# Kernel optimization log

Hardware: AMD Instinct MI355X
Metric: run time of the kernel (lower is better)

Reference implementation:

```python
"""Hybrid diffusion / flow-matching backbone layer over latent tokens with a context prefix.

Each layer is a single pre-RMSNorm, adaLN-modulated mixer sub-layer. Two token mixers run in
parallel on the same modulated input: (A) multi-head latent attention (low-rank compressed
q and kv, decoupled shared rotary key using 2-D axial rotary positions) and (B) 2-D
neighbourhood attention over the latent grid with a learned per-head relative-position bias.
Both draw their inputs from ONE combined input projection; each branch has a Mamba-style
SiLU gate path, is projected to D_MODEL, and the branches are merged by per-channel sigmoid
gates followed by one output projection. Context tokens pass through the same weights
(modulated by c_ctx), read only context; latent queries attend to their latent keys plus all
context keys in one softmax.

Inputs: x (BATCH, SEQ, D_MODEL), c (BATCH, D_MODEL), ctx (BATCH, CTX_LEN, D_MODEL),
        c_ctx (D_MODEL,), plus per-layer weights with a leading DEPTH axis.
Output: (BATCH, SEQ, D_MODEL) latent stream after the final RMSNorm.
"""
import jax, jax.numpy as jnp
from jax import lax
import numpy as np

D_MODEL = 1024
BATCH = 4
SEQ = 4096
DEPTH = 1

GRID_W = 64
CTX_LEN = 256
MLA_HEADS = 8
MLA_NOPE = 64
MLA_ROPE = 32
MLA_V = 64
Q_LORA = 256
KV_LORA = 128
MLA_WIDTH = MLA_HEADS * MLA_V
NA_HEADS = 8
NA_DIM = 64
NA_KR = 8
NA_KC = 16
NA_WIDTH = NA_HEADS * NA_DIM

ROPE_THETA = 10000.0
Q_BLOCK = 128
EPS = 1e-6

KV_SPLITS = (KV_LORA, MLA_ROPE, NA_WIDTH, NA_WIDTH)
Q_SPLITS = (Q_LORA, MLA_WIDTH, NA_WIDTH, NA_WIDTH, D_MODEL, D_MODEL)
KV_COLS = KV_LORA + MLA_ROPE + 2 * NA_WIDTH
IN_WIDTH = KV_COLS + Q_LORA + MLA_WIDTH + 2 * NA_WIDTH + 2 * D_MODEL


def rmsnorm(x, g):
    xf = x.astype(jnp.float32)
    y = xf * lax.rsqrt(jnp.mean(xf * xf, axis=-1, keepdims=True) + EPS)
    return (y * g.astype(jnp.float32)).astype(x.dtype)


def split_cols(p, sizes):
    idx = np.cumsum(np.array(sizes))[:-1].tolist()
    return jnp.split(p, idx, axis=-1)


def heads(t, n):
    b, s, _ = t.shape
    return t.reshape(b, s, n, -1)


def rope_1d(x, pos):
    half = x.shape[-1] // 2
    freqs = ROPE_THETA ** (-jnp.arange(half, dtype=jnp.float32) / half)
    ang = pos.astype(jnp.float32)[:, None] * freqs[None, :]
    cos = jnp.cos(ang)[None, :, None, :]
    sin = jnp.sin(ang)[None, :, None, :]
    x1 = x[..., :half].astype(jnp.float32)
    x2 = x[..., half:].astype(jnp.float32)
    out = jnp.concatenate([x1 * cos - x2 * sin, x2 * cos + x1 * sin], axis=-1)
    return out.astype(x.dtype)


def rope_2d(x, rows, cols):
    d = x.shape[-1] // 2
    return jnp.concatenate([rope_1d(x[..., :d], rows), rope_1d(x[..., d:], cols)], axis=-1)


def mla_q(cq, g_cq, w_uq):
    b, s, _ = cq.shape
    q = (rmsnorm(cq, g_cq) @ w_uq).reshape(b, s, MLA_HEADS, MLA_NOPE + MLA_ROPE)
    return q[..., :MLA_NOPE], q[..., MLA_NOPE:]


def mla_kv(ckv, g_ckv, w_ukv):
    b, s, _ = ckv.shape
    kv = (rmsnorm(ckv, g_ckv) @ w_ukv).reshape(b, s, MLA_HEADS, MLA_NOPE + MLA_V)
    return kv[..., :MLA_NOPE], kv[..., MLA_NOPE:]


def block_attention(q, k, v, scale):
    b, s, h, dk = q.shape
    dv = v.shape[-1]
    nb = s // Q_BLOCK
    qb = q.reshape(b, nb, Q_BLOCK, h, dk).transpose(1, 0, 2, 3, 4)

    def one(qblk):
        sc = jnp.einsum('bqhd,bkhd->bhqk', qblk, k, preferred_element_type=jnp.float32) * scale
        p = jax.nn.softmax(sc, axis=-1).astype(v.dtype)
        return jnp.einsum('bhqk,bkhd->bqhd', p, v)

    o = lax.map(one, qb)
    return o.transpose(1, 0, 2, 3, 4).reshape(b, s, h * dv)


def neighborhood_attention(q, k, v, kc, vc, rpb):
    b, s, h, d = q.shape
    rows = s // GRID_W
    kr = min(NA_KR, rows)
    qg = q.reshape(b, rows, GRID_W, h, d)
    kg = k.reshape(b, rows, GRID_W, h, d)
    vg = v.reshape(b, rows, GRID_W, h, d)
    col = jnp.arange(GRID_W)
    c_start = jnp.clip(col - NA_KC // 2, 0, GRID_W - NA_KC)
    c_idx = c_start[:, None] + jnp.arange(NA_KC)[None, :]
    c_off = c_idx - col[:, None] + (NA_KC - 1)
    scale = d ** -0.5

    def one_row(r):
        r_start = jnp.clip(r - kr // 2, 0, rows - kr)
        k_slab = lax.dynamic_slice_in_dim(kg, r_start, kr, axis=1)
        v_slab = lax.dynamic_slice_in_dim(vg, r_start, kr, axis=1)
        k_win = k_slab[:, :, c_idx]
        v_win = v_slab[:, :, c_idx]
        qr = lax.dynamic_index_in_dim(qg, r, axis=1, keepdims=False)
        r_off = r_start + jnp.arange(kr) - r + (NA_KR - 1)
        bias = rpb[:, r_off[:, None, None], c_off[None, :, :]]
        bias = bias.transpose(0, 2, 1, 3).reshape(h, GRID_W, kr * NA_KC).astype(jnp.float32)
        s_win = jnp.einsum('bwhd,brwchd->bhwrc', qr, k_win, preferred_element_type=jnp.float32)
        s_win = s_win.reshape(b, h, GRID_W, kr * NA_KC) * scale + bias[None]
        s_ctx = jnp.einsum('bwhd,blhd->bhwl', qr, kc, preferred_element_type=jnp.float32) * scale
        p = jax.nn.softmax(jnp.concatenate([s_win, s_ctx], axis=-1), axis=-1).astype(v.dtype)
        p_win = p[..., :kr * NA_KC].reshape(b, h, GRID_W, kr, NA_KC)
        p_ctx = p[..., kr * NA_KC:]
        return (jnp.einsum('bhwrc,brwchd->bwhd', p_win, v_win)
                + jnp.einsum('bhwl,blhd->bwhd', p_ctx, vc))

    o = lax.map(one_row, jnp.arange(rows))
    return o.transpose(1, 0, 2, 3, 4).reshape(b, s, h * d)


def setup_inputs(seed: int = 0) -> dict:
    key = jax.random.key(seed)
    ks = jax.random.split(key, 20)
    n = jax.random.normal
    D = D_MODEL
    return {
        "x": n(ks[0], (BATCH, SEQ, D), jnp.float32),
        "c": n(ks[1], (BATCH, D), jnp.float32),
        "ctx": n(ks[2], (BATCH, CTX_LEN, D), jnp.float32),
        "c_ctx": n(ks[3], (D,), jnp.float32),
        "w_mod": n(ks[4], (DEPTH, D, 3 * D), jnp.float32) * (0.5 * D ** -0.5),
        "b_mod": n(ks[5], (DEPTH, 3 * D), jnp.float32) * 0.01,
        "norm_g": 1.0 + 0.05 * n(ks[6], (DEPTH, D), jnp.float32),
        "w_in": n(ks[7], (DEPTH, D, IN_WIDTH), jnp.float32) * D ** -0.5,
        "g_cq": 1.0 + 0.05 * n(ks[8], (DEPTH, Q_LORA), jnp.float32),
        "w_uq": n(ks[9], (DEPTH, Q_LORA, MLA_HEADS * (MLA_NOPE + MLA_ROPE)), jnp.float32) * Q_LORA ** -0.5,
        "g_ckv": 1.0 + 0.05 * n(ks[10], (DEPTH, KV_LORA), jnp.float32),
        "w_ukv": n(ks[11], (DEPTH, KV_LORA, MLA_HEADS * (MLA_NOPE + MLA_V)), jnp.float32) * KV_LORA ** -0.5,
        "rpb": 0.02 * n(ks[12], (DEPTH, NA_HEADS, 2 * NA_KR - 1, 2 * NA_KC - 1), jnp.float32),
        "w_oa": n(ks[13], (DEPTH, MLA_WIDTH, D), jnp.float32) * MLA_WIDTH ** -0.5,
        "w_ob": n(ks[14], (DEPTH, NA_WIDTH, D), jnp.float32) * NA_WIDTH ** -0.5,
        "w_out": n(ks[15], (DEPTH, D, D), jnp.float32) * D ** -0.5,
        "final_g": 1.0 + 0.05 * n(ks[16], (D,), jnp.float32),
    }


def reference(x, c, ctx, c_ctx, w_mod, b_mod, norm_g, w_in, g_cq, w_uq, g_ckv, w_ukv,
              rpb, w_oa, w_ob, w_out, final_g):
    b, s, _ = x.shape
    t = jnp.arange(s)
    row_pos = t // GRID_W
    col_pos = t % GRID_W
    mla_scale = (MLA_NOPE + MLA_ROPE) ** -0.5
    na_scale = NA_DIM ** -0.5
    sc = jax.nn.silu(c)
    scc = jax.nn.silu(c_ctx)
    for i in range(DEPTH):
        last = i == DEPTH - 1
        shift, scale, gate = jnp.split((sc @ w_mod[i] + b_mod[i])[:, None, :], 3, axis=-1)
        shift_c, scale_c, gate_c = jnp.split(scc @ w_mod[i] + b_mod[i], 3, axis=-1)
        h = rmsnorm(x, norm_g[i]) * (1 + scale) + shift
        hc = rmsnorm(ctx, norm_g[i]) * (1 + scale_c) + shift_c

        ckv, kr, kb, vb, cq, za, qb, zb, ga, gb = split_cols(h @ w_in[i], KV_SPLITS + Q_SPLITS)
        if last:
            c_ckv, c_kr, c_kb, c_vb = split_cols(hc @ w_in[i][:, :KV_COLS], KV_SPLITS)
        else:
            (c_ckv, c_kr, c_kb, c_vb, c_cq, c_za, c_qb, c_zb, c_ga, c_gb) = split_cols(
                hc @ w_in[i], KV_SPLITS + Q_SPLITS)

        qa_n, qa_r = mla_q(cq, g_cq[i], w_uq[i])
        qa = jnp.concatenate([qa_n, rope_2d(qa_r, row_pos, col_pos)], axis=-1)
        ka_n, va = mla_kv(ckv, g_ckv[i], w_ukv[i])
        ka_r = rope_2d(kr[:, :, None, :], row_pos, col_pos)
        ka = jnp.concatenate([ka_n, jnp.broadcast_to(ka_r, ka_n.shape[:-1] + (MLA_ROPE,))], axis=-1)
        kca_n, vca = mla_kv(c_ckv, g_ckv[i], w_ukv[i])
        kca = jnp.concatenate(
            [kca_n, jnp.broadcast_to(c_kr[:, :, None, :], kca_n.shape[:-1] + (MLA_ROPE,))], axis=-1)
        oa = block_attention(qa, jnp.concatenate([ka, kca], axis=1),
                             jnp.concatenate([va, vca], axis=1), mla_scale)

        ob = neighborhood_attention(heads(qb, NA_HEADS), heads(kb, NA_HEADS), heads(vb, NA_HEADS),
                                    heads(c_kb, NA_HEADS), heads(c_vb, NA_HEADS), rpb[i])

        ya = (oa * jax.nn.silu(za)) @ w_oa[i]
        yb = (ob * jax.nn.silu(zb)) @ w_ob[i]
        y = (jax.nn.sigmoid(ga) * ya + jax.nn.sigmoid(gb) * yb) @ w_out[i]

        if not last:
            qca_n, qca_r = mla_q(c_cq, g_cq[i], w_uq[i])
            oca = block_attention(jnp.concatenate([qca_n, qca_r], axis=-1), kca, vca, mla_scale)
            ocb = block_attention(heads(c_qb, NA_HEADS), heads(c_kb, NA_HEADS),
                                  heads(c_vb, NA_HEADS), na_scale)
            yca = (oca * jax.nn.silu(c_za)) @ w_oa[i]
            ycb = (ocb * jax.nn.silu(c_zb)) @ w_ob[i]
            yc = (jax.nn.sigmoid(c_ga) * yca + jax.nn.sigmoid(c_gb) * ycb) @ w_out[i]
            ctx = ctx + gate_c * yc

        x = x + gate * y
    return rmsnorm(x, final_g)
```

## Files before the change

### kernel.hip

```cpp
#include <hip/hip_runtime.h>
#include <hip/hip_bf16.h>
#include <cstdio>
#include <cstdint>
#include <cmath>

#ifndef MK_N_LAUNCHES
#define MK_N_LAUNCHES 1
#endif

namespace pg8 {
#define PG8_LAS __attribute__((address_space(3)))
typedef unsigned short bf16_t;
typedef short bf16x8 __attribute__((ext_vector_type(8)));
typedef float f32x4 __attribute__((ext_vector_type(4)));
typedef unsigned u32x4 __attribute__((ext_vector_type(4)));
typedef unsigned u32x2 __attribute__((ext_vector_type(2)));
constexpr int BM = 256, BK = 64, HALF = 128, HTB = HALF * BK * 2  , STAGE_BYTES = 8 * HTB, NXCD = 8, WGM = 8;

__host__ __device__ __forceinline__ int lds_byte(int r, int c) { const int st = (r >> 4) * 2 + (c >> 5), rr = r & 15, cc = c & 31, ob = rr * 64 + cc * 2; return st * 1024 + (ob ^ (((ob >> 9) & 1) << 5)); }
__host__ __device__ __forceinline__ void stage_rc(int b, int& R, int& C) { const int st = b / 1024, sb = b % 1024, swz = sb ^ (((sb >> 9) & 1) << 5); R = (st >> 1) * 16 + swz / 64; C = (st & 1) * 32 + (swz % 64) / 2; }
__host__ __device__ __forceinline__ int perm32(int rho) { const int n = rho >> 4, i = rho & 15; return 8 * (i >> 2) + 4 * n + (i & 3); }

struct Unit { int ta, tb, kind; };
typedef float f32x2_cv __attribute__((ext_vector_type(2))); typedef __bf16 bf16x2_cv __attribute__((ext_vector_type(2)));
__device__ __forceinline__ unsigned cvt_pk_bf16(float lo, float hi) { const f32x2_cv v = {lo, hi}; const bf16x2_cv b = __builtin_convertvector(v, bf16x2_cv); return __builtin_bit_cast(unsigned, b); }

template <class Epi, class Sched, bool ALIGN_EPI = false, bool SP2 = false>
__device__ __forceinline__ void gemm_phase(PG8_LAS unsigned char* lds, const int K, const Sched& S, const Epi& E) {
    const int tid = threadIdx.x, wid = __builtin_amdgcn_readfirstlane(tid >> 6), lane = tid & 63, wr = wid >> 2, wc = wid & 3, fr = lane & 15, fq = lane >> 4;
    const int nt = K / BK;
    unsigned voffA[2], voffB[2];
#pragma unroll
    for (int i = 0; i < 2; ++i) { int R, C; stage_rc(tid * 16 + i * 8192, R, C); const int Rb = Epi::PERM ? ((R & ~31) + perm32(R & 31)) : R;
        voffA[i] = (unsigned)(R * K + C) * 2u; voffB[i] = (unsigned)(Rb * K + C) * 2u; }
    const size_t kstep = (size_t)(BK * 2);
    const size_t hstep = (size_t)HALF * K * 2;
    const unsigned ldsw = (unsigned)wid * 1024u;
    const int aoff = lds_byte(wr * 64 + fr, fq * 8), boff = lds_byte(wc * 32 + fr, fq * 8);
#define PG8_SA(b, h) (((b) * 2 + (h)) * HTB)
#define PG8_SB(b, h) ((4 + (b) * 2 + (h)) * HTB)
#define PG8_STAGE(bufoff, gbase, voff) do { _Pragma("unroll") for (int _i = 0; _i < 2; ++_i) \
        __builtin_amdgcn_global_load_lds((const unsigned*)((const char*)(gbase) + (voff)[_i]), (PG8_LAS unsigned*)(lds + (bufoff) + ldsw + _i * 8192), 16, 0, 0); } while (0)
#define PG8_LDA(dst, b, h) do { _Pragma("unroll") for (int m = 0; m < 4; ++m) _Pragma("unroll") for (int k = 0; k < 2; ++k) dst[m][k] = *(const PG8_LAS bf16x8*)(lds + PG8_SA(b, h) + aoff + m * 2048 + k * 1024); } while (0)
#define PG8_LDB(dst, b, h) do { _Pragma("unroll") for (int n = 0; n < 2; ++n) _Pragma("unroll") for (int k = 0; k < 2; ++k) dst[n][k] = *(const PG8_LAS bf16x8*)(lds + PG8_SB(b, h) + boff + n * 2048 + k * 1024); } while (0)
#define PG8_MMA(ai, bj, At, Bt) do { __builtin_amdgcn_s_setprio(1); _Pragma("unroll") for (int m = 0; m < 4; ++m) _Pragma("unroll") for (int n = 0; n < 2; ++n) _Pragma("unroll") for (int k = 0; k < 2; ++k) \
        acc[ai][bj][m][n] = __builtin_amdgcn_mfma_f32_16x16x32_bf16(Bt[n][k], At[m][k], acc[ai][bj][m][n], 0, 0, 0); __builtin_amdgcn_s_setprio(0); } while (0)
#define PG8_WAIT_V(n) asm volatile("s_waitcnt vmcnt(" #n ")" ::: "memory")
#define PG8_WAIT_L(n) asm volatile("s_waitcnt lgkmcnt(" #n ")" ::: "memory")
#define PG8_BAR __builtin_amdgcn_s_barrier()
#define PG8_SCHED __builtin_amdgcn_sched_barrier(0)
    Unit cur, nxt; int ui = 0;
    if (!S.next(0, cur)) return;
    f32x4 acc[2][2][4][2];
#pragma unroll
    for (int a = 0; a < 2; ++a)
#pragma unroll
        for (int b = 0; b < 2; ++b)
#pragma unroll
            for (int m = 0; m < 4; ++m)
#pragma unroll
                for (int n = 0; n < 2; ++n) acc[a][b][m][n] = (f32x4){0.f, 0.f, 0.f, 0.f};
    bf16x8 At[4][2], B0[2][2], B1[2][2];
// ... 314 lines not shown
#pragma unroll
        for (int j = 0; j < 4; ++j) { v[j] = x4[64 * j]; s += (v[j][0] * v[j][0] + v[j][1] * v[j][1]) + (v[j][2] * v[j][2] + v[j][3] * v[j][3]); }
        const float rstd = 1.0f / sqrtf(wave_sum(s) * (1.f / DM) + EPS);
        const f32x4* g4 = (const f32x4*)P.norm_g + lane;
        const f32x4* sh4 = (const f32x4*)(MOD + mb * 3072) + lane;
        const f32x4* sc4 = (const f32x4*)(MOD + mb * 3072 + 1024) + lane;
        unsigned long long* o8 = (unsigned long long*)(H + (size_t)row * DM) + lane;
#pragma unroll
        for (int j = 0; j < 4; ++j) {
            const f32x4 g = g4[64 * j], sh = sh4[64 * j], sc = sc4[64 * j];
            f32x4 h;
#pragma unroll
            for (int e = 0; e < 4; ++e) h[e] = (v[j][e] * rstd * g[e]) * (1.f + sc[e]) + sh[e];
            o8[64 * j] = (unsigned long long)pk2(h[0], h[1]) | ((unsigned long long)pk2(h[2], h[3]) << 32);
        }
    }
}

using pg8::Unit;
using pg8::cvt_pk_bf16;
__device__ __forceinline__ v4u pack8(const f32x4& a, const f32x4& b) { v4u w; w.x = cvt_pk_bf16(a[0], a[1]); w.y = cvt_pk_bf16(a[2], a[3]); w.z = cvt_pk_bf16(b[0], b[1]); w.w = cvt_pk_bf16(b[2], b[3]); return w; }

__device__ __forceinline__ void rope8(float (&v)[8], int fq, int t, const float2* tab) {
    const int pos = (fq < 2) ? (t >> 6) : (t & 63);
    const float sgn = (fq & 1) ? 1.f : -1.f;
#pragma unroll
    for (int i = 0; i < 8; ++i) { const float pv = __shfl_xor(v[i], 16); const float2 cs = tab[pos * 8 + i]; v[i] = v[i] * cs.x + sgn * pv * cs.y; }
}

struct SchedG1 {
    int G, c; const char* H; const char* W;
    static constexpr size_t TS = (size_t)256 * 1024 * 2;
    __device__ __forceinline__ bool next(int i, Unit& u) const {
        const int L = i * G + c; if (L >= 1300) return false;
        int pm, pn;
        if (L < 1280) tile_remap(L, 64, 20, pm, pn); else { const int k = L - 1280; pm = 64 + k / 5; pn = k % 5; }
        if (pn == 3 || pn == 4) { u.kind = 1; u.ta = pn; u.tb = pm; } else { u.kind = 0; u.ta = pm; u.tb = pn; }
        return true;
    }
    __device__ __forceinline__ const char* aptr(const Unit& u) const { return (u.kind == 1 ? W : H) + (size_t)u.ta * TS; }
    __device__ __forceinline__ const char* bptr(const Unit& u) const { return (u.kind == 1 ? H : W) + (size_t)u.tb * TS; }
};
struct EpiG1 {
    static constexpr bool PERM = true, AFTER_DRAIN = false;
    unsigned char* ws; unsigned char* dout;
    __device__ __forceinline__ void operator()(const f32x4 (&acc)[2][2][4][2], const Unit& u, int wr, int wc, int fr, int fq) const {
        using pg8::HALF;
        if (u.kind == 1) {
            bf16* VBT = (bf16*)(ws + WS_VBT);
#pragma unroll
            for (int bj = 0; bj < 2; ++bj) {
                int b, t; row_bt(256 * u.tb + HALF * bj + 32 * wc + 8 * fq, b, t);
#pragma unroll
                for (int ai = 0; ai < 2; ++ai)
#pragma unroll
                    for (int m = 0; m < 4; ++m) { const int vc = 256 * (u.ta - 3) + HALF * ai + 64 * wr + 16 * m + fr, h = vc >> 6, dv = vc & 63;
                        *(v4u*)(VBT + ((size_t)((b * NH + h) * 64 + dv)) * TK + t) = pack8(acc[ai][bj][m][0], acc[ai][bj][m][1]); }
            }
            return;
        }
        const int pn = u.tb;
        const float2* tab = (const float2*)(ws + WS_ROPE);
#pragma unroll
        for (int ai = 0; ai < 2; ++ai)
#pragma unroll
            for (int m = 0; m < 4; ++m) {
                const int row = 256 * u.ta + HALF * ai + 64 * wr + 16 * m + fr; int b, t; row_bt(row, b, t);
                float qq = 0.f;
#pragma unroll
// ... 11 lines not shown
                            bf16* KA = (bf16*)(dout + DO_KA);
#pragma unroll
                            for (int h = 0; h < NH; ++h) *(v4u*)(KA + ((size_t)(b * NH + h) * TK + t) * 96 + 64 + 8 * fq) = w;
                        }
                    } else if (pn <= 2) {
                        const int kc = 256 * (pn - 1) + col, h = kc >> 6, d = kc & 63;
                        *(v4u*)((bf16*)(ws + WS_KB) + ((size_t)(b * NH + h) * TK + t) * 64 + d) = pack8(v0, v1);
                    } else if (pn == 5) {
                        *(v4u*)((bf16*)(ws + WS_CQ) + (size_t)row * 256 + col) = pack8(v0, v1);
                        qq += (v0[0] * v0[0] + v0[1] * v0[1]) + (v0[2] * v0[2] + v0[3] * v0[3]) + (v1[0] * v1[0] + v1[1] * v1[1]) + (v1[2] * v1[2] + v1[3] * v1[3]);
                    } else if (pn <= 7 || (pn >= 10 && pn <= 11)) {
                        bf16* dst = (bf16*)(ws + (pn <= 7 ? WS_SZA : WS_SZB)) + (size_t)row * 512 + 256 * (pn <= 7 ? pn - 6 : pn - 10) + col;
                        f32x4 a, c2;
#pragma unroll
                        for (int e = 0; e < 4; ++e) { a[e] = siluf_(v0[e]); c2[e] = siluf_(v1[e]); }
                        *(v4u*)dst = pack8(a, c2);
                    } else if (pn <= 9) {
                        const int qc = 256 * (pn - 8) + col, h = qc >> 6, d = qc & 63;
                        *(v4u*)((bf16*)(ws + WS_QB) + ((size_t)(b * NH + h) * SEQ + t) * 64 + d) = pack8(v0 * NA_C2, v1 * NA_C2);
                    } else {
                        bf16* dst = (bf16*)(ws + (pn <= 15 ? WS_SGA : WS_SGB)) + (size_t)row * 1024 + 256 * (pn <= 15 ? pn - 12 : pn - 16) + col;
                        f32x4 a, c2;
#pragma unroll
                        for (int e = 0; e < 4; ++e) { a[e] = sigmoidf_(v0[e]); c2[e] = sigmoidf_(v1[e]); }
                        *(v4u*)dst = pack8(a, c2);
                    }
                }
                if (pn == 5) { qq += __shfl_xor(qq, 16); qq += __shfl_xor(qq, 32); if (fq == 0) ((float*)(ws + WS_SSQQ))[row * 4 + wc] = qq; }
            }
    }
};

struct SchedG23 {
    int G, c; const char* wsb;
    static constexpr size_t TS = (size_t)256 * 256 * 2;
    __device__ __forceinline__ bool next(int i, Unit& u) const {
        const int L = i * G + c; if (L >= 464) return false;
        if (L < 192) { u.kind = 0; u.ta = L % 64; u.tb = L / 64; return true; }
        const int k = L - 192, pm = k % 68, pn = k / 68;
        if (pn < 2) { u.kind = 1; u.ta = pm; u.tb = pn; } else { u.kind = 2; u.ta = pn; u.tb = pm; }
        return true;
    }
    __device__ __forceinline__ const char* aptr(const Unit& u) const { const size_t o = (u.kind == 0) ? WS_CQ : (u.kind == 1) ? WS_T0 : WS_WUKV; return wsb + o + (size_t)u.ta * TS; }
    __device__ __forceinline__ const char* bptr(const Unit& u) const { const size_t o = (u.kind == 0) ? WS_WUQ : (u.kind == 1) ? WS_WUKV : WS_T0; return wsb + o + (size_t)u.tb * TS; }
};
struct EpiG23 {
    static constexpr bool PERM = true, AFTER_DRAIN = false;
    unsigned char* ws; unsigned char* dout;
    __device__ __forceinline__ void operator()(const f32x4 (&acc)[2][2][4][2], const Unit& u, int wr, int wc, int fr, int fq) const {
        using pg8::HALF;
        const float* SSQKV = (const float*)(ws + WS_SSQKV);
        if (u.kind == 2) {
            bf16* VAT = (bf16*)(dout + DO_VAT);
#pragma unroll
            for (int bj = 0; bj < 2; ++bj) {
                const int tok0 = 256 * u.tb + HALF * bj + 32 * wc + 8 * fq; int b, t; row_bt(tok0, b, t);
                float rs[8];
                { const f32x4 ss = *(const f32x4*)(SSQKV + (size_t)(tok0 + (fr & 7)) * 4); const float mine = 1.0f / sqrtf(((ss[0] + ss[1]) + (ss[2] + ss[3])) * (1.f / 128.f) + EPS);
#pragma unroll
                  for (int i = 0; i < 8; ++i) rs[i] = __shfl(mine, (fq << 4) + i); }
#pragma unroll
                for (int ai = 0; ai < 2; ++ai)
#pragma unroll
                    for (int m = 0; m < 4; ++m) { const int vc = 256 * (u.ta - 2) + HALF * ai + 64 * wr + 16 * m + fr, h = vc >> 6, dv = vc & 63;
                        f32x4 a = acc[ai][bj][m][0], c2 = acc[ai][bj][m][1];
#pragma unroll
                        for (int e = 0; e < 4; ++e) { a[e] *= rs[e]; c2[e] *= rs[4 + e]; }
                        *(v4u*)(VAT + ((size_t)((b * NH + h) * 64 + dv)) * TK + t) = pack8(a, c2); }
            }
            return;
        }
        const float2* tab = (const float2*)(ws + WS_ROPE);
#pragma unroll
        for (int ai = 0; ai < 2; ++ai)
#pragma unroll
            for (int m = 0; m < 4; ++m) {
                const int row = 256 * u.ta + HALF * ai + 64 * wr + 16 * m + fr; int b, t; row_bt(row, b, t);
                if (u.kind == 0) {
                    const f32x4 ss = *(const f32x4*)((const float*)(ws + WS_SSQQ) + (size_t)row * 4);
                    const float f = MLA_C2 / sqrtf(((ss[0] + ss[1]) + (ss[2] + ss[3])) * (1.f / 256.f) + EPS);
                    bf16* QA = (bf16*)(ws + WS_QA);
#pragma unroll
                    for (int bj = 0; bj < 2; ++bj) {
                        const f32x4 v0 = acc[ai][bj][m][0] * f, v1 = acc[ai][bj][m][1] * f;
                        if (u.tb < 2) { const int qc = 256 * u.tb + HALF * bj + 32 * wc + 8 * fq, h = qc >> 6, d = qc & 63;
                            *(v4u*)(QA + ((size_t)(b * NH + h) * SEQ + t) * 96 + d) = pack8(v0, v1);
                        } else { const int h = 4 * bj + wc;
                            float v[8] = {v0[0], v0[1], v0[2], v0[3], v1[0], v1[1], v1[2], v1[3]};
                            rope8(v, fq, t, tab);
                            v4u w; w.x = cvt_pk_bf16(v[0], v[1]); w.y = cvt_pk_bf16(v[2], v[3]); w.z = cvt_pk_bf16(v[4], v[5]); w.w = cvt_pk_bf16(v[6], v[7]);
                            *(v4u*)(QA + ((size_t)(b * NH + h) * SEQ + t) * 96 + 64 + 8 * fq) = w; }
                    }
                } else {
                    const f32x4 ss = *(const f32x4*)(SSQKV + (size_t)row * 4);
                    const float f = 1.0f / sqrtf(((ss[0] + ss[1]) + (ss[2] + ss[3])) * (1.f / 128.f) + EPS);
                    bf16* KA = (bf16*)(dout + DO_KA);
#pragma unroll
                    for (int bj = 0; bj < 2; ++bj) { const int kc = 256 * u.tb + HALF * bj + 32 * wc + 8 * fq, h = kc >> 6, d = kc & 63;
                        *(v4u*)(KA + ((size_t)(b * NH + h) * TK + t) * 96 + d) = pack8(acc[ai][bj][m][0] * f, acc[ai][bj][m][1] * f); }
                }
            }
    }
};

struct SchedG4 {
    int G, c; const char* OA; const char* OB; const char* WOA; const char* WOB;
    static constexpr size_t TS = (size_t)256 * 512 * 2;
    __device__ __forceinline__ bool next(int j, Unit& u) const {
        const int tile = c + (j >> 1) * G; if (tile >= 256) return false;
        tile_remap(tile, 64, 4, u.ta, u.tb); u.kind = j & 1; return true;
    }
    __device__ __forceinline__ const char* aptr(const Unit& u) const { return (u.kind ? OB : OA) + (size_t)u.ta * TS; }
    __device__ __forceinline__ const char* bptr(const Unit& u) const { return (u.kind ? WOB : WOA) + (size_t)u.tb * TS; }
};
struct EpiG4 {
    static constexpr bool PERM = true, AFTER_DRAIN = false;
    unsigned char* ws; float* scratch;
    __device__ __forceinline__ void operator()(const f32x4 (&acc)[2][2][4][2], const Unit& u, int wr, int wc, int fr, int fq) const {
        using pg8::HALF;
        const bf16* SG = (const bf16*)(ws + (u.kind ? WS_SGB : WS_SGA));
        bf16* Mb = (bf16*)(ws + WS_M);
#pragma unroll
        for (int ai = 0; ai < 2; ++ai) {
            v4u g[4][2], t1[4][2];
#pragma unroll
            for (int m = 0; m < 4; ++m)
#pragma unroll
                for (int bj = 0; bj < 2; ++bj) {
                    const size_t off = (size_t)(256 * u.ta + HALF * ai + 64 * wr + 16 * m + fr) * 1024 + 256 * u.tb + HALF * bj + 32 * wc + 8 * fq;
                    g[m][bj] = *(const v4u*)(SG + off);
                    if (u.kind) t1[m][bj] = *(const v4u*)(Mb + off); else t1[m][bj] = (v4u){0u, 0u, 0u, 0u};
                }
#pragma unroll
            for (int m = 0; m < 4; ++m)
#pragma unroll
                for (int bj = 0; bj < 2; ++bj) {
                    const size_t off = (size_t)(256 * u.ta + HALF * ai + 64 * wr + 16 * m + fr) * 1024 + 256 * u.tb + HALF * bj + 32 * wc + 8 * fq;
// ... 258 lines not shown
    constexpr int DK = 64; constexpr bool NA = true;
    constexpr int KROW = DK * 2 + 16, KCH = DK / 8  , NKC = 64 * KCH, KT_BYTES = 64 * KROW, VT_BYTES = 64 * VROW, SUB = KT_BYTES + VT_BYTES, BUF = 2 * SUB;
    const int r32 = lane & 31, hi = lane >> 5;
    const int q0 = qblk * 256;
    const bf16* Kh = Kg + (size_t)(b * NH + h) * TK * DK;
    const bf16* Vh = Vtg + (size_t)(b * NH + h) * 64 * TK;
    int ntiles, kr_lo = 0, nwin = 0, rq = 0, cq = 0, rs = 0, cs = 0;
    unsigned vmask0 = 0u, vmask1 = 0u;
    if (NA) { const int r0 = qblk * 4; auto rst = [](int r) { int s = r - 4; s = s < 0 ? 0 : s; return s > 56 ? 56 : s; };
        kr_lo = rst(r0); nwin = rst(r0 + 3) + 8 - kr_lo; ntiles = nwin + 4;
        rq = r0 + (wave >> 1); cq = 32 * (wave & 1) + r32; rs = rst(rq); cs = cq - 8; cs = cs < 0 ? 0 : cs; cs = cs > 48 ? 48 : cs;
        for (int i = 0; i < 16; ++i) { const int kc = crow(i, hi); vmask0 |= ((unsigned)(kc - cs) < 16u ? 1u : 0u) << i; vmask1 |= ((unsigned)(kc + 32 - cs) < 16u ? 1u : 0u) << i; }
        LAS float* bt = (LAS float*)(lds + ATT_RPB_OFF);
        for (int i = tid; i < 15 * 31; i += 512) bt[i] = rpb[h * 465 + i] * LOG2E;
    } else ntiles = TK / 64;
    bf16x8 qf[DK / 16];
    { const bf16* qp = Qg + ((size_t)(b * NH + h) * SEQ + q0 + 32 * wave + r32) * DK + 8 * hi;
#pragma unroll
      for (int s = 0; s < DK / 16; ++s) qf[s] = *(const bf16x8*)(qp + 16 * s); }
    auto tile_tok = [&](int j) -> int { if (NA) return j < nwin ? (kr_lo + j) * 64 : SEQ + (j - nwin) * 64; return j * 64; };
    v4u kreg[2], vreg[2];
    const int kc0 = tid;
    auto gload = [&](int jp) {
#pragma unroll
        for (int sub = 0; sub < 2; ++sub) { const int j = 2 * jp + sub; if (j < ntiles) { const int tok = tile_tok(j);
            kreg[sub] = *(const v4u*)((const unsigned char*)(Kh + (size_t)tok * DK) + (size_t)kc0 * 16);
            vreg[sub] = *(const v4u*)((const unsigned char*)(Vh + (size_t)(tid >> 3) * TK + tok) + (tid & 7) * 16); } } };
    auto lstore = [&](int buf, int jp) {
#pragma unroll
        for (int sub = 0; sub < 2; ++sub) { if (2 * jp + sub < ntiles) { LAS unsigned char* base = lds + buf * BUF + sub * SUB;
            *(LAS v4u*)(base + (kc0 / KCH) * KROW + (kc0 % KCH) * 16) = kreg[sub];
            LAS unsigned char* vp = base + KT_BYTES + (tid >> 3) * VROW + (tid & 7) * 16;
            *(LAS v2u*)vp = (v2u){vreg[sub].x, vreg[sub].y}; *(LAS v2u*)(vp + 8) = (v2u){vreg[sub].z, vreg[sub].w}; } } };
    float m_run = 0.f, l_run = 0.f; bool started = false;
    f32x16 o0 = {}, o1 = {};
    const int npairs = (ntiles + 1) >> 1;
    gload(0); lstore(0, 0); __syncthreads();
    for (int jp = 0; jp < npairs; ++jp) {
        const bool more = (jp + 1 < npairs);
        if (more) gload(jp + 1);
#pragma unroll
        for (int sub = 0; sub < 2; ++sub) {
        const int j = 2 * jp + sub;
        bool active = (j < ntiles); int krow = 0;
        if (NA && j < nwin) { krow = kr_lo + j; active = (krow >= rs && krow < rs + 8); }
        if (active) {
            const LAS unsigned char* kb = lds + (jp & 1) * BUF + sub * SUB;
            const LAS unsigned char* vb = kb + KT_BYTES;
            f32x16 s0, s1, negm;
#pragma unroll
            for (int i = 0; i < 16; ++i) negm[i] = -m_run;
#pragma unroll
            for (int s = 0; s < DK / 16; ++s) {
                const bf16x8 k0 = *(const LAS bf16x8*)(kb + r32 * KROW + (16 * s + 8 * hi) * 2);
                const bf16x8 k1 = *(const LAS bf16x8*)(kb + (32 + r32) * KROW + (16 * s + 8 * hi) * 2);
                s0 = __builtin_amdgcn_mfma_f32_32x32x16_bf16(k0, qf[s], s == 0 ? negm : s0, 0, 0, 0);
                s1 = __builtin_amdgcn_mfma_f32_32x32x16_bf16(k1, qf[s], s == 0 ? negm : s1, 0, 0, 0);
            }
            if (NA && j < nwin) {
                const LAS float* bt = (const LAS float*)(lds + ATT_RPB_OFF) + (krow - rq + 7) * 31 + (15 - cq);
#pragma unroll
                for (int i = 0; i < 16; ++i) {
                    const LAS float* bp = bt + 4 * hi;
                    const int kci = (i & 3) + 8 * (i >> 2);
                    { const float bv = bp[kci]; s0[i] = ((vmask0 >> i) & 1u) ? s0[i] + bv : -1e30f; }
                    { const float bv = bp[kci + 32]; s1[i] = ((vmask1 >> i) & 1u) ? s1[i] + bv : -1e30f; }
                }
            }
            float mx = fmaxf(s0[0], s1[0]);
#pragma unroll
            for (int i = 1; i < 16; ++i) mx = fmaxf(mx, fmaxf(s0[i], s1[i]));
            mx = fmaxf(mx, __shfl_xor(mx, 32));
            if (!started || __any(mx > 4.0f)) {
                const float d = started ? fmaxf(mx, 0.f) : mx;
                const float alpha = started ? __builtin_amdgcn_exp2f(-d) : 0.f;
                m_run += d; l_run *= alpha; started = true;
#pragma unroll
                for (int i = 0; i < 16; ++i) { o0[i] *= alpha; o1[i] *= alpha; s0[i] -= d; s1[i] -= d; }
            }
            float ls = 0.f;
#pragma unroll
            for (int i = 0; i < 16; ++i) { s0[i] = __builtin_amdgcn_exp2f(s0[i]); s1[i] = __builtin_amdgcn_exp2f(s1[i]); ls += s0[i] + s1[i]; }
            l_run += ls;
            bf16x8 pb[2][2];
#pragma unroll
            for (int kk = 0; kk < 2; ++kk) {
                v4u w0, w1;
                w0.x = cvt_pk_bf16(s0[8 * kk + 0], s0[8 * kk + 1]); w0.y = cvt_pk_bf16(s0[8 * kk + 2], s0[8 * kk + 3]); w0.z = cvt_pk_bf16(s0[8 * kk + 4], s0[8 * kk + 5]); w0.w = cvt_pk_bf16(s0[8 * kk + 6], s0[8 * kk + 7]);
                w1.x = cvt_pk_bf16(s1[8 * kk + 0], s1[8 * kk + 1]); w1.y = cvt_pk_bf16(s1[8 * kk + 2], s1[8 * kk + 3]); w1.z = cvt_pk_bf16(s1[8 * kk + 4], s1[8 * kk + 5]); w1.w = cvt_pk_bf16(s1[8 * kk + 6], s1[8 * kk + 7]);
                pb[0][kk] = __builtin_bit_cast(bf16x8, w0); pb[1][kk] = __builtin_bit_cast(bf16x8, w1);
            }
#pragma unroll
            for (int u = 0; u < 2; ++u)
#pragma unroll
                for (int kk = 0; kk < 2; ++kk) {
                    const int koff = (32 * u + 16 * kk + 4 * hi) * 2;
                    const LAS unsigned char* v0p = vb + r32 * VROW + koff;
                    const LAS unsigned char* v1p = vb + (32 + r32) * VROW + koff;
                    const s16x4 a0 = *(const LAS s16x4*)v0p, a1 = *(const LAS s16x4*)(v0p + 16);
                    const s16x4 c0 = *(const LAS s16x4*)v1p, c1 = *(const LAS s16x4*)(v1p + 16);
                    const bf16x8 vf0 = {a0[0], a0[1], a0[2], a0[3], a1[0], a1[1], a1[2], a1[3]};
                    const bf16x8 vf1 = {c0[0], c0[1], c0[2], c0[3], c1[0], c1[1], c1[2], c1[3]};
                    o0 = __builtin_amdgcn_mfma_f32_32x32x16_bf16(vf0, pb[u][kk], o0, 0, 0, 0);
                    o1 = __builtin_amdgcn_mfma_f32_32x32x16_bf16(vf1, pb[u][kk], o1, 0, 0, 0);
                }
        }
        }
        if (more) lstore((jp + 1) & 1, jp + 1);
        __syncthreads();
    }
    const float lt = l_run + __shfl_xor(l_run, 32);
    const float inv = 1.0f / lt;
    bf16* zp = SZ + ((size_t)(b * SEQ + q0 + 32 * wave + r32)) * 512 + h * 64;
#pragma unroll
    for (int dt = 0; dt < 2; ++dt)
// ... 115 lines not shown
                o1 = __builtin_amdgcn_mfma_f32_32x32x16_bf16(V8(va[u][kk][1]), pb, o1, 0, 0, 0);
            }
        __builtin_amdgcn_sched_barrier(0);
#pragma unroll
        for (int u = 0; u < 2; ++u)
#pragma unroll
            for (int kk = 0; kk < 2; ++kk) {
                const bf16x8 pb = PFRAG(1, u, kk);
                o0 = __builtin_amdgcn_mfma_f32_32x32x16_bf16(V8(vb2[u][kk][0]), pb, o0, 0, 0, 0);
                o1 = __builtin_amdgcn_mfma_f32_32x32x16_bf16(V8(vb2[u][kk][1]), pb, o1, 0, 0, 0);
            }
#undef KFRAG
#undef VFRAG
#undef PFRAG
#undef V8
        if (more) lstore((j + 1) & 1);
        __syncthreads();
    }
    const float lt = l_run + __shfl_xor(l_run, 32);
    const float inv = 1.0f / lt;
    bf16* zp = SZ + ((size_t)(b * SEQ + q0 + 32 * wave + r32)) * 512 + h * 64;
#pragma unroll
    for (int dt = 0; dt < 2; ++dt)
#pragma unroll
        for (int g = 0; g < 4; ++g) {
            bf16* p = zp + 32 * dt + 8 * g + 4 * hi;
            const v2u z = *(const v2u*)p;
            const f32x16& o = dt ? o1 : o0;
            v2u w; w.x = cvt_pk_bf16(o[4 * g + 0] * inv * bf_lo(z.x), o[4 * g + 1] * inv * bf_hi(z.x)); w.y = cvt_pk_bf16(o[4 * g + 2] * inv * bf_lo(z.y), o[4 * g + 3] * inv * bf_hi(z.y));
            *(v2u*)p = w;
        }
}

__device__ __forceinline__ void p4_attention(const Ptrs& P, LAS unsigned char* lds, int tid, int lane, int wave, int G) {
    const int bx = blockIdx.x; const int vcu = (G % 8 == 0) ? (bx % 8) * (G / 8) + bx / 8 : bx;
    for (int u = vcu; u < 1024; u += G) {
        if (u < 512) { const int bh = u >> 4, qb = u & 15;
            attn_unit_mla2(lds, (const bf16*)(P.ws + WS_QA), (const bf16*)((unsigned char*)P.out + DO_KA), (const bf16*)((unsigned char*)P.out + DO_VAT), (bf16*)(P.ws + WS_SZA), bh >> 3, bh & 7, qb, tid, lane, wave);
        } else { const int v = u - 512, bh = v >> 4, qb = v & 15;
            attn_unit_na2(lds, (const bf16*)(P.ws + WS_QB), (const bf16*)(P.ws + WS_KB), (const bf16*)(P.ws + WS_VBT), (bf16*)(P.ws + WS_SZB), P.rpb, bh >> 3, bh & 7, qb, tid, lane, wave);
        }
    }
}

struct Args { Ptrs p; int ph_lo, ph_hi; };
constexpr int N_PHASES = 8;
__global__ void __launch_bounds__(NWAVES * 64, 2) mk_fwd(Args args) {
    extern __shared__ __attribute__((aligned(16))) unsigned char lds_raw[];
    LAS unsigned char* lds = (LAS unsigned char*)lds_raw;
    const Ptrs& P = args.p;
    const int tid = threadIdx.x, lane = tid & 63, wave = __builtin_amdgcn_readfirstlane(tid >> 6);
    const int G = gridDim.x;
    volatile LAS unsigned* MISC = (volatile LAS unsigned*)(lds + MISC_OFF);
    for (int u = tid; u < 32; u += NWAVES * 64) MISC[u] = 0u;
    __syncthreads();
    XcdBarrier bar; bar.bar = (unsigned*)(P.ws + WS_CTL) + CW_BAR; bar.x = 0; bar.st = nullptr;
    if (MK_N_LAUNCHES == 1) bar = xcd_barrier_post((unsigned*)(P.ws + WS_CTL) + CW_BAR, MISC + 8);
    const int lo = args.ph_lo, hi = args.ph_hi;
    int K1024 = 1024, K512 = 512, K256 = 256; asm volatile("" : "+s"(K1024), "+s"(K512), "+s"(K256));
#ifndef PH_MASK
#define PH_MASK 0xff
#endif
#define IN(k) (((PH_MASK >> (k)) & 1) && lo <= (k) && (k) < hi)
#define SEAM(k) do { if (IN(k) && IN((k) + 1)) xcd_barrier(bar); } while (0)
    unsigned char* ws = P.ws; unsigned char* dout = (unsigned char*)P.out;

    if (IN(0)) { p0_gemv(P, lds, tid, lane, wave, G); }
    SEAM(0);
    if (IN(1)) { p0_weights(P, lds, tid, lane, wave, G); p1_hconv(P, lane, wave, G); }
    SEAM(1);
    if (IN(2)) { SchedG1 S{G, (int)blockIdx.x, (const char*)(ws + WS_H), (const char*)(ws + WS_WIN)}; EpiG1 E{ws, dout};
        pg8::gemm_phase<EpiG1, SchedG1, true, true>(lds, K1024, S, E); }
    SEAM(2);
    if (IN(3)) { SchedG23 S{G, (int)blockIdx.x, (const char*)ws}; EpiG23 E{ws, dout};
        pg8::gemm_phase<EpiG23, SchedG23, true, true>(lds, K256, S, E); }
    SEAM(3);
    if (IN(4)) { p4_attention(P, lds, tid, lane, wave, G); }
    SEAM(4);
    if (IN(5)) { SchedG4 S{G, (int)blockIdx.x, (const char*)(ws + WS_SZA), (const char*)(ws + WS_SZB), (const char*)(ws + WS_WOA), (const char*)(ws + WS_WOB)}; EpiG4 E{ws, P.out};
        pg8::gemm_phase<EpiG4, SchedG4, true, true>(lds, K512, S, E); }
    SEAM(5);
    const bool fuse_final = (G == 256) && IN(6) && IN(7);
    if (IN(6)) { SchedG5 S{G, (int)blockIdx.x, (const char*)(ws + WS_M), (const char*)(ws + WS_WOUT)};
        if (fuse_final) { EpiG5F E{ws, P.x, P.out, P.final_g}; pg8::gemm_phase<EpiG5F, SchedG5, false, true>(lds, K1024, S, E); }
        else { EpiG5 E{ws, P.x, P.out}; pg8::gemm_phase<EpiG5, SchedG5, true, true>(lds, K1024, S, E); } }
    if (!fuse_final) {
    SEAM(6);
    if (IN(7)) { p7_final(P, lane, wave, G); }
    }
#undef IN
#undef SEAM
}

extern "C" void kernel_launch(void* const* d_in, const int* in_sizes, int n_in, void* d_out, int out_size, void* d_ws, size_t ws_size, hipStream_t stream) {
    static int grid = 0;
    if (grid == 0) {
        if (n_in != 17 || in_sizes[0] != MLAT * DM || out_size != MLAT * DM || ws_size < WS_END) { fprintf(stderr, "kernel_launch: unexpected shapes (n_in %d, ws %zu); nothing launched\n", n_in, ws_size); grid = -1; return; }
        int dev = 0, cus = 0, per_cu = 0;
        if (hipGetDevice(&dev) != hipSuccess || hipDeviceGetAttribute(&cus, hipDeviceAttributeMultiprocessorCount, dev) != hipSuccess) { grid = -1; return; }
        if (hipFuncSetAttribute((const void*)mk_fwd, hipFuncAttributeMaxDynamicSharedMemorySize, LDS_BYTES) != hipSuccess) { fprintf(stderr, "kernel_launch: hipFuncSetAttribute failed\n"); grid = -1; return; }
        if (hipOccupancyMaxActiveBlocksPerMultiprocessor(&per_cu, (const void*)mk_fwd, NWAVES * 64, LDS_BYTES) != hipSuccess || per_cu < 1) fprintf(stderr, "kernel_launch: occupancy query says %d\n", per_cu);
        (void)hipGetLastError();
        grid = cus;
    }
    if (grid < 0) return;
    if (hipMemsetAsync((char*)d_ws + WS_CTL, 0, CTL_ZERO_BYTES, stream) != hipSuccess) { fprintf(stderr, "kernel_launch: memset failed\n"); return; }
    Args a{};
    const float** pp = (const float**)&a.p;
    for (int i = 0; i < 17; ++i) pp[i] = (const float*)d_in[i];
    a.p.out = (float*)d_out; a.p.ws = (unsigned char*)d_ws;
// ... 10 lines not shown
```

Baseline: 722.1 us.

## Defer context-token GEMM tiles into later phases and overlap with attention via counter

Moves the context-row tiles of the input projection and of the up-projection GEMMs out of their original phases into the following phases. Context KV up-projection now runs at the start of the attention phase, signalled through an atomic counter, while neighbourhood attention runs first and MLA attention waits on the counter. This removes tail imbalance at the grid barriers. The online softmax is also rewritten to track an explicit running max instead of a lazy rescale flag. Risks include a spin-wait with a timeout break, and the counter is never visibly reset between launches.

```diff
diff --git a/kernel.hip b/kernel.hip
--- a/kernel.hip
+++ b/kernel.hip
@@ -27,7 +27,8 @@
 
 template <class Epi, class Sched, bool ALIGN_EPI = false, bool SP2 = false>
 __device__ __forceinline__ void gemm_phase(PG8_LAS unsigned char* lds, const int K, const Sched& S, const Epi& E) {
-    const int tid = threadIdx.x, wid = __builtin_amdgcn_readfirstlane(tid >> 6), lane = tid & 63, wr = wid >> 2, wc = wid & 3, fr = lane & 15, fq = lane >> 4;
+    int tid = threadIdx.x; asm volatile("" : "+v"(tid));
+    const int wid = __builtin_amdgcn_readfirstlane(tid >> 6), lane = tid & 63, wr = wid >> 2, wc = wid & 3, fr = lane & 15, fq = lane >> 4;
     const int nt = K / BK;
     unsigned voffA[2], voffB[2];
 #pragma unroll
@@ -408,9 +409,22 @@
     int G, c; const char* H; const char* W;
     static constexpr size_t TS = (size_t)256 * 1024 * 2;
     __device__ __forceinline__ bool next(int i, Unit& u) const {
-        const int L = i * G + c; if (L >= 1300) return false;
+        const int L = i * G + c; if (L >= 1280) return false;
         int pm, pn;
-        if (L < 1280) tile_remap(L, 64, 20, pm, pn); else { const int k = L - 1280; pm = 64 + k / 5; pn = k % 5; }
+        tile_remap(L, 64, 20, pm, pn);
+        if (pn == 3 || pn == 4) { u.kind = 1; u.ta = pn; u.tb = pm; } else { u.kind = 0; u.ta = pm; u.tb = pn; }
+        return true;
+    }
+    __device__ __forceinline__ const char* aptr(const Unit& u) const { return (u.kind == 1 ? W : H) + (size_t)u.ta * TS; }
+    __device__ __forceinline__ const char* bptr(const Unit& u) const { return (u.kind == 1 ? H : W) + (size_t)u.tb * TS; }
+};
+struct SchedG1C {
+    int nC, c; const char* H; const char* W;
+    static constexpr size_t TS = (size_t)256 * 1024 * 2;
+    __device__ __forceinline__ bool next(int i, Unit& u) const {
+        if (c >= nC) return false;
+        const int k = i * nC + c; if (k >= 20) return false;
+        const int pm = 64 + k / 5, pn = k % 5;
         if (pn == 3 || pn == 4) { u.kind = 1; u.ta = pn; u.tb = pm; } else { u.kind = 0; u.ta = pm; u.tb = pn; }
         return true;
     }
@@ -488,12 +502,13 @@
 };
 
 struct SchedG23 {
-    int G, c; const char* wsb;
+    int first, cnt, c; const char* wsb;
     static constexpr size_t TS = (size_t)256 * 256 * 2;
     __device__ __forceinline__ bool next(int i, Unit& u) const {
-        const int L = i * G + c; if (L >= 464) return false;
+        if (c < first) return false;
+        const int L = i * cnt + (c - first); if (L >= 448) return false;
         if (L < 192) { u.kind = 0; u.ta = L % 64; u.tb = L / 64; return true; }
-        const int k = L - 192, pm = k % 68, pn = k / 68;
+        const int k = L - 192, pm = k % 64, pn = k / 64;
         if (pn < 2) { u.kind = 1; u.ta = pm; u.tb = pn; } else { u.kind = 2; u.ta = pn; u.tb = pm; }
         return true;
     }
@@ -559,6 +574,18 @@
     }
 };
 
+struct SchedG23C {
+    int nC, c; const char* wsb;
+    static constexpr size_t TS = (size_t)256 * 256 * 2;
+    __device__ __forceinline__ bool next(int i, Unit& u) const {
+        if (c >= nC) return false;
+        const int k = i * nC + c; if (k >= 16) return false;
+        if (k < 8) { u.kind = 1; u.ta = 64 + (k >> 1); u.tb = k & 1; } else { const int kk = k - 8; u.kind = 2; u.ta = 2 + (kk >> 2); u.tb = 64 + (kk & 3); }
+        return true;
+    }
+    __device__ __forceinline__ const char* aptr(const Unit& u) const { const size_t o = (u.kind == 1) ? WS_T0 : WS_WUKV; return wsb + o + (size_t)u.ta * TS; }
+    __device__ __forceinline__ const char* bptr(const Unit& u) const { const size_t o = (u.kind == 1) ? WS_WUKV : WS_T0; return wsb + o + (size_t)u.tb * TS; }
+};
 struct SchedG4 {
     int G, c; const char* OA; const char* OB; const char* WOA; const char* WOB;
     static constexpr size_t TS = (size_t)256 * 512 * 2;
@@ -883,7 +910,7 @@
             *(LAS v4u*)(base + (kc0 / KCH) * KROW + (kc0 % KCH) * 16) = kreg[sub];
             LAS unsigned char* vp = base + KT_BYTES + (tid >> 3) * VROW + (tid & 7) * 16;
             *(LAS v2u*)vp = (v2u){vreg[sub].x, vreg[sub].y}; *(LAS v2u*)(vp + 8) = (v2u){vreg[sub].z, vreg[sub].w}; } } };
-    float m_run = 0.f, l_run = 0.f; bool started = false;
+    float m_run = -1e30f, l_run = 0.f;
     f32x16 o0 = {}, o1 = {};
     const int npairs = (ntiles + 1) >> 1;
     gload(0); lstore(0, 0); __syncthreads();
@@ -898,15 +925,13 @@
         if (active) {
             const LAS unsigned char* kb = lds + (jp & 1) * BUF + sub * SUB;
             const LAS unsigned char* vb = kb + KT_BYTES;
-            f32x16 s0, s1, negm;
-#pragma unroll
-            for (int i = 0; i < 16; ++i) negm[i] = -m_run;
+            f32x16 s0 = {}, s1 = {};
 #pragma unroll
             for (int s = 0; s < DK / 16; ++s) {
                 const bf16x8 k0 = *(const LAS bf16x8*)(kb + r32 * KROW + (16 * s + 8 * hi) * 2);
                 const bf16x8 k1 = *(const LAS bf16x8*)(kb + (32 + r32) * KROW + (16 * s + 8 * hi) * 2);
-                s0 = __builtin_amdgcn_mfma_f32_32x32x16_bf16(k0, qf[s], s == 0 ? negm : s0, 0, 0, 0);
-                s1 = __builtin_amdgcn_mfma_f32_32x32x16_bf16(k1, qf[s], s == 0 ? negm : s1, 0, 0, 0);
+                s0 = __builtin_amdgcn_mfma_f32_32x32x16_bf16(k0, qf[s], s0, 0, 0, 0);
+                s1 = __builtin_amdgcn_mfma_f32_32x32x16_bf16(k1, qf[s], s1, 0, 0, 0);
             }
             if (NA && j < nwin) {
                 const LAS float* bt = (const LAS float*)(lds + ATT_RPB_OFF) + (krow - rq + 7) * 31 + (15 - cq);
@@ -922,16 +947,16 @@
 #pragma unroll
             for (int i = 1; i < 16; ++i) mx = fmaxf(mx, fmaxf(s0[i], s1[i]));
             mx = fmaxf(mx, __shfl_xor(mx, 32));
-            if (!started || __any(mx > 4.0f)) {
-                const float d = started ? fmaxf(mx, 0.f) : mx;
-                const float alpha = started ? __builtin_amdgcn_exp2f(-d) : 0.f;
-                m_run += d; l_run *= alpha; started = true;
-#pragma unroll
-                for (int i = 0; i < 16; ++i) { o0[i] *= alpha; o1[i] *= alpha; s0[i] -= d; s1[i] -= d; }
+            if (__any(mx > m_run + 4.0f)) {
+                const float mnew = fmaxf(m_run, mx);
+                const float alpha = __builtin_amdgcn_exp2f(m_run - mnew);
+                m_run = mnew; l_run *= alpha;
+#pragma unroll
+                for (int i = 0; i < 16; ++i) { o0[i] *= alpha; o1[i] *= alpha; }
             }
             float ls = 0.f;
 #pragma unroll
-            for (int i = 0; i < 16; ++i) { s0[i] = __builtin_amdgcn_exp2f(s0[i]); s1[i] = __builtin_amdgcn_exp2f(s1[i]); ls += s0[i] + s1[i]; }
+            for (int i = 0; i < 16; ++i) { s0[i] = __builtin_amdgcn_exp2f(s0[i] - m_run); s1[i] = __builtin_amdgcn_exp2f(s1[i] - m_run); ls += s0[i] + s1[i]; }
             l_run += ls;
             bf16x8 pb[2][2];
 #pragma unroll
@@ -1113,15 +1138,17 @@
         }
 }
 
+constexpr int CW_CTXKV = 12288;
 __device__ __forceinline__ void p4_attention(const Ptrs& P, LAS unsigned char* lds, int tid, int lane, int wave, int G) {
     const int bx = blockIdx.x; const int vcu = (G % 8 == 0) ? (bx % 8) * (G / 8) + bx / 8 : bx;
-    for (int u = vcu; u < 1024; u += G) {
-        if (u < 512) { const int bh = u >> 4, qb = u & 15;
-            attn_unit_mla2(lds, (const bf16*)(P.ws + WS_QA), (const bf16*)((unsigned char*)P.out + DO_KA), (const bf16*)((unsigned char*)P.out + DO_VAT), (bf16*)(P.ws + WS_SZA), bh >> 3, bh & 7, qb, tid, lane, wave);
-        } else { const int v = u - 512, bh = v >> 4, qb = v & 15;
-            attn_unit_na2(lds, (const bf16*)(P.ws + WS_QB), (const bf16*)(P.ws + WS_KB), (const bf16*)(P.ws + WS_VBT), (bf16*)(P.ws + WS_SZB), P.rpb, bh >> 3, bh & 7, qb, tid, lane, wave);
-        }
-    }
+    for (int u = vcu; u < 512; u += G) { const int bh = u >> 4, qb = u & 15;
+        attn_unit_na2(lds, (const bf16*)(P.ws + WS_QB), (const bf16*)(P.ws + WS_KB), (const bf16*)(P.ws + WS_VBT), (bf16*)(P.ws + WS_SZB), P.rpb, bh >> 3, bh & 7, qb, tid, lane, wave); }
+    if (tid == 0) { unsigned* cnt = (unsigned*)(P.ws + WS_CTL) + CW_CTXKV; unsigned spins = 0;
+        while (__hip_atomic_load(cnt, __ATOMIC_RELAXED, __HIP_MEMORY_SCOPE_AGENT) < 16u) { __builtin_amdgcn_s_sleep(2); if (++spins > (1u << 22)) break; }
+        __builtin_amdgcn_fence(__ATOMIC_ACQUIRE, "agent"); asm volatile("s_waitcnt vmcnt(0)" ::: "memory"); }
+    __syncthreads();
+    for (int u = vcu; u < 512; u += G) { const int bh = u >> 4, qb = u & 15;
+        attn_unit_mla2(lds, (const bf16*)(P.ws + WS_QA), (const bf16*)((unsigned char*)P.out + DO_KA), (const bf16*)((unsigned char*)P.out + DO_VAT), (bf16*)(P.ws + WS_SZA), bh >> 3, bh & 7, qb, tid, lane, wave); }
 }
 
 struct Args { Ptrs p; int ph_lo, ph_hi; };
@@ -1153,10 +1180,19 @@
     if (IN(2)) { SchedG1 S{G, (int)blockIdx.x, (const char*)(ws + WS_H), (const char*)(ws + WS_WIN)}; EpiG1 E{ws, dout};
         pg8::gemm_phase<EpiG1, SchedG1, true, true>(lds, K1024, S, E); }
     SEAM(2);
-    if (IN(3)) { SchedG23 S{G, (int)blockIdx.x, (const char*)ws}; EpiG23 E{ws, dout};
-        pg8::gemm_phase<EpiG23, SchedG23, true, true>(lds, K256, S, E); }
+    const int nCtx = (G >= 64) ? 20 : G, g23_first = (G >= 64) ? 20 : 0;
+    if (IN(3)) { { SchedG1C S{nCtx, (int)blockIdx.x, (const char*)(ws + WS_H), (const char*)(ws + WS_WIN)}; EpiG1 E{ws, dout}; pg8::gemm_phase<EpiG1, SchedG1C, true, true>(lds, K1024, S, E); }
+        { SchedG23 S{g23_first, G - g23_first, (int)blockIdx.x, (const char*)ws}; EpiG23 E{ws, dout}; pg8::gemm_phase<EpiG23, SchedG23, true, true>(lds, K256, S, E); } }
     SEAM(3);
-    if (IN(4)) { p4_attention(P, lds, tid, lane, wave, G); }
+    if (IN(4)) {
+        const int nKv = (G >= 16) ? 16 : G; int my_units = 0; for (int k = (int)blockIdx.x; k < 16 && (int)blockIdx.x < nKv; k += nKv) ++my_units;
+        { SchedG23C S{nKv, (int)blockIdx.x, (const char*)ws}; EpiG23 E{ws, dout}; pg8::gemm_phase<EpiG23, SchedG23C, true, true>(lds, K256, S, E); }
+        if (my_units > 0) {
+            asm volatile("s_waitcnt vmcnt(0)" ::: "memory"); __syncthreads();
+            if (tid == 0) { __builtin_amdgcn_fence(__ATOMIC_RELEASE, "agent"); asm volatile("s_waitcnt vmcnt(0)" ::: "memory");
+                __hip_atomic_fetch_add((unsigned*)(ws + WS_CTL) + CW_CTXKV, (unsigned)my_units, __ATOMIC_RELAXED, __HIP_MEMORY_SCOPE_AGENT); }
+        }
+        p4_attention(P, lds, tid, lane, wave, G); }
     SEAM(4);
     if (IN(5)) { SchedG4 S{G, (int)blockIdx.x, (const char*)(ws + WS_SZA), (const char*)(ws + WS_SZB), (const char*)(ws + WS_WOA), (const char*)(ws + WS_WOB)}; EpiG4 E{ws, P.out};
         pg8::gemm_phase<EpiG4, SchedG4, true, true>(lds, K512, S, E); }
```

After: 715.1 us. About the same (-1.0%).
